# Performance work log

Measured on AMD Instinct MI355X. Metric: run time of the kernel, lower is better.

## Reference

```python
import jax, jax.numpy as jnp
from jax import lax
import numpy as np

D_MODEL = 1024
BATCH = 16
SEQ = 2048
DEPTH = 1
DEC_BATCH = 128
DEC_SEQ = 8
PAST_LEN = 16384

PLE_DIM = 256
D_FF = 2816
NORM_EPS = 1e-6
GDN_HEADS = 4
GDN_DK = 128
GDN_DV = 128
GDN_CONV = 4
GDN_CHUNK = 64
SWA_HEADS = 8
SWA_KV_HEADS = 2
SWA_HD = 64
WINDOW = 128
ROT_DIM = SWA_HD // 4
ROPE_THETA = 500000.0

GDN_QK_W = GDN_HEADS * GDN_DK
GDN_V_W = GDN_HEADS * GDN_DV
GDN_CONV_W = 2 * GDN_QK_W + GDN_V_W
SWA_Q_W = SWA_HEADS * SWA_HD
SWA_KV_W = SWA_KV_HEADS * SWA_HD
MIX_W = GDN_V_W + SWA_Q_W
IN_SIZES = (GDN_CONV_W, GDN_V_W, GDN_HEADS, GDN_HEADS, SWA_Q_W, SWA_KV_W, SWA_KV_W)
IN_W = sum(IN_SIZES)


def rmsnorm(x, g):
    xf = x.astype(jnp.float32)
    xf = xf * lax.rsqrt(jnp.mean(xf * xf, axis=-1, keepdims=True) + NORM_EPS)
    return (xf * g.astype(jnp.float32)).astype(x.dtype)


def swiglu(x, w_gu, w_down):
    gate, up = jnp.split(x @ w_gu, 2, axis=-1)
    return (jax.nn.silu(gate) * up) @ w_down


def l2norm(x):
    return x * lax.rsqrt(jnp.sum(x * x, axis=-1, keepdims=True) + 1e-6)


def causal_conv(x, buf, w):
    T = x.shape[1]
    full = jnp.concatenate([buf.astype(x.dtype), x], axis=1)
    out = full[:, 0:T] * w[0]
    for j in range(1, GDN_CONV):
        out = out + full[:, j:j + T] * w[j]
    return jax.nn.silu(out), full[:, -(GDN_CONV - 1):]


def rope_partial(x, pos):
    half = ROT_DIM // 2
    inv = ROPE_THETA ** (-jnp.arange(half, dtype=jnp.float32) * 2.0 / ROT_DIM)
    ang = pos.astype(jnp.float32)[:, None] * inv[None, :]
    cos = jnp.cos(ang)[None, :, None, :]
    sin = jnp.sin(ang)[None, :, None, :]
    xf = x.astype(jnp.float32)
    x1 = xf[..., :half]
    x2 = xf[..., half:ROT_DIM]
    out = jnp.concatenate([x1 * cos - x2 * sin, x2 * cos + x1 * sin, xf[..., ROT_DIM:]], axis=-1)
    return out.astype(x.dtype)


def sink_softmax(s, mask, sinks):
    s = jnp.where(mask, s, -jnp.inf)
    sk = sinks.astype(jnp.float32).reshape(SWA_KV_HEADS, SWA_HEADS // SWA_KV_HEADS)[:, :, None, None]
    m = jnp.maximum(jnp.max(s, axis=-1, keepdims=True), sk)
    p = jnp.exp(s - m)
    return p / (jnp.sum(p, axis=-1, keepdims=True) + jnp.exp(sk - m))


def swa_prompt(q, k, v, sinks):
    B, T = q.shape[:2]
    G = SWA_HEADS // SWA_KV_HEADS
    NB = T // WINDOW
    qb = q.reshape(B, NB, WINDOW, SWA_KV_HEADS, G, SWA_HD)
    pad = ((0, 0), (WINDOW, 0), (0, 0), (0, 0))
    kp = jnp.pad(k, pad).reshape(B, NB + 1, WINDOW, SWA_KV_HEADS, SWA_HD)
    vp = jnp.pad(v, pad).reshape(B, NB + 1, WINDOW, SWA_KV_HEADS, SWA_HD)
    kk = jnp.concatenate([kp[:, :-1], kp[:, 1:]], axis=2)
    vv = jnp.concatenate([vp[:, :-1], vp[:, 1:]], axis=2)
    s = jnp.einsum('bnqkgd,bnskd->bnkgqs', qb, kk, preferred_element_type=jnp.float32) * (SWA_HD ** -0.5)
    blk = jnp.arange(NB)[:, None] * WINDOW
    qpos = blk + jnp.arange(WINDOW)[None, :]
    kpos = blk - WINDOW + jnp.arange(2 * WINDOW)[None, :]
    diff = qpos[:, :, None] - kpos[:, None, :]
    mask = (diff >= 0) & (diff < WINDOW) & (kpos[:, None, :] >= 0)
    p = sink_softmax(s, mask[:, None, None], sinks)
    o = jnp.einsum('bnkgqs,bnskd->bnqkgd', p.astype(vv.dtype), vv)
    return o.reshape(B, T, SWA_Q_W)


def swa_sample(q, k, v, k_buf, v_buf, sinks):
    B, T = q.shape[:2]
    G = SWA_HEADS // SWA_KV_HEADS
    wb = k_buf.shape[1]
    kk = jnp.concatenate([k_buf.astype(k.dtype), k], axis=1)
    vv = jnp.concatenate([v_buf.astype(v.dtype), v], axis=1)
    qg = q.reshape(B, T, SWA_KV_HEADS, G, SWA_HD)
    s = jnp.einsum('bqkgd,bskd->bkgqs', qg, kk, preferred_element_type=jnp.float32) * (SWA_HD ** -0.5)
    qpos = PAST_LEN + jnp.arange(T)
    kpos = jnp.concatenate([PAST_LEN - wb + jnp.arange(wb), qpos])
    diff = qpos[:, None] - kpos[None, :]
    mask = (diff >= 0) & (diff < WINDOW)
    p = sink_softmax(s, mask, sinks)
    o = jnp.einsum('bkgqs,bskd->bqkgd', p.astype(vv.dtype), vv)
    return o.reshape(B, T, SWA_Q_W), kk[:, -wb:], vv[:, -wb:]


def gated_delta_chunked(q, k, v, g, beta, S0):
    B, T, H, _ = q.shape
    dv = v.shape[-1]
    C = min(GDN_CHUNK, T)
    N = -(-T // C)
    pad = N * C - T

    def prep(x):
        x = jnp.pad(x, [(0, 0), (0, pad)] + [(0, 0)] * (x.ndim - 2))
        x = x.reshape((B, N, C) + x.shape[2:])
        return jnp.moveaxis(x, (1, 3), (0, 2))

    qc, kc, vc, gcs, bc = prep(q), prep(k), prep(v), prep(g), prep(beta)
    gc = jnp.cumsum(gcs, axis=-1)
    tri = jnp.tril(jnp.ones((C, C), bool))
    strict = jnp.tril(jnp.ones((C, C), bool), -1)
    decay = jnp.exp(jnp.where(tri, gc[..., :, None] - gc[..., None, :], -jnp.inf))
    kb = kc * bc[..., None]
    vb = vc * bc[..., None]
    A = jnp.where(strict, jnp.einsum('nbhid,nbhjd->nbhij', kb, kc) * decay, 0.0)
    Tm = A + jnp.eye(C, dtype=A.dtype)
    u = lax.linalg.triangular_solve(Tm, vb, left_side=True, lower=True)
    w = lax.linalg.triangular_solve(Tm, kb * jnp.exp(gc)[..., None], left_side=True, lower=True)
    qk = jnp.einsum('nbhid,nbhjd->nbhij', qc, kc) * decay
    glast = gc[..., -1]
    kdec = kc * jnp.exp(glast[..., None] - gc)[..., None]
    qdec = qc * jnp.exp(gc)[..., None]

    def step(S, xs):
        qd, kd, u_, w_, qk_, gl = xs
        v_new = u_ - jnp.einsum('bhcd,bhde->bhce', w_, S)
        o = jnp.einsum('bhcd,bhde->bhce', qd, S) + jnp.einsum('bhij,bhje->bhie', qk_, v_new)
        S = S * jnp.exp(gl)[..., None, None] + jnp.einsum('bhcd,bhce->bhde', kd, v_new)
        return S, o

    S, o = lax.scan(step, S0, (qdec, kdec, u, w, qk, glast))
    o = jnp.moveaxis(o, (0, 2), (1, 3)).reshape(B, N * C, H, dv)[:, :T]
    return o, S


def layer(x, p, lp, S0, conv_buf, kv_buf, pos0):
    B, T, _ = x.shape
    f32 = jnp.float32
    h = x + 0.5 * swiglu(rmsnorm(x, lp['norm_ffn1']), lp['ffn1_gu'], lp['ffn1_down'])
    n = rmsnorm(h, lp['norm_mix'])
    proj = n @ lp['w_in']
    qkv_pre, z, a, b, q_s, k_s, v_s = jnp.split(proj, np.cumsum(IN_SIZES)[:-1].tolist(), axis=-1)
    qkv, new_conv = causal_conv(qkv_pre, conv_buf, lp['conv_w'])
    qg, kg, vg = jnp.split(qkv.astype(f32), [GDN_QK_W, 2 * GDN_QK_W], axis=-1)
    qg = l2norm(qg.reshape(B, T, GDN_HEADS, GDN_DK)) * (GDN_DK ** -0.5)
    kg = l2norm(kg.reshape(B, T, GDN_HEADS, GDN_DK))
    vg = vg.reshape(B, T, GDN_HEADS, GDN_DV)
    gdec = -jnp.exp(lp['a_log'].astype(f32)) * jax.nn.softplus(a.astype(f32) + lp['dt_bias'].astype(f32))
    beta = jax.nn.sigmoid(b.astype(f32))
    o_g, S_new = gated_delta_chunked(qg, kg, vg, gdec, beta, S0.astype(f32))
    o_g = rmsnorm(o_g, lp['gdn_norm']) * jax.nn.silu(z.reshape(B, T, GDN_HEADS, GDN_DV).astype(f32))
    o_g = o_g.reshape(B, T, GDN_V_W).astype(x.dtype)
    pos = pos0 + jnp.arange(T)
    q_s = rope_partial(q_s.reshape(B, T, SWA_HEADS, SWA_HD), pos)
    k_s = rope_partial(k_s.reshape(B, T, SWA_KV_HEADS, SWA_HD), pos)
    v_s = v_s.reshape(B, T, SWA_KV_HEADS, SWA_HD)
    if kv_buf is None:
        o_s = swa_prompt(q_s, k_s, v_s, lp['sinks'])
        new_k, new_v = k_s[:, -WINDOW:], v_s[:, -WINDOW:]
    else:
        o_s, new_k, new_v = swa_sample(q_s, k_s, v_s, kv_buf[0], kv_buf[1], lp['sinks'])
    h = h + jnp.concatenate([o_g, o_s], axis=-1) @ lp['w_out']
    h = h + 0.5 * swiglu(rmsnorm(h, lp['norm_ffn2']), lp['ffn2_gu'], lp['ffn2_down'])
    h = h + jax.nn.sigmoid(rmsnorm(h, lp['norm_ple']) @ lp['ple_gate']) * (p @ lp['ple_proj'])
    return h, S_new.astype(S0.dtype), new_conv, new_k, new_v


def setup_inputs(seed: int = 0) -> dict:
    key = jax.random.key(seed)
    ks = jax.random.split(key, 32)
    f32 = jnp.float32

    def nrm(k, shape, scale):
        return jax.random.normal(k, shape, f32) * scale

    def gain(k, dim):
        return 1.0 + 0.02 * jax.random.normal(k, (DEPTH, dim), f32)

    wb = min(WINDOW, PAST_LEN)
    return {
        'x_prompt': nrm(ks[0], (BATCH, SEQ, D_MODEL), 1.0),
        'x_sample': nrm(ks[1], (DEC_BATCH, DEC_SEQ, D_MODEL), 1.0),
        'state_gdn': nrm(ks[2], (DEPTH, DEC_BATCH, GDN_HEADS, GDN_DK, GDN_DV), GDN_DK ** -0.5),
        'state_conv': nrm(ks[3], (DEPTH, DEC_BATCH, GDN_CONV - 1, GDN_CONV_W), 1.0),
        'cache_swa_k': nrm(ks[4], (DEPTH, DEC_BATCH, wb, SWA_KV_HEADS, SWA_HD), 1.0),
        'cache_swa_v': nrm(ks[5], (DEPTH, DEC_BATCH, wb, SWA_KV_HEADS, SWA_HD), 1.0),
        'p_prompt': nrm(ks[6], (DEPTH, BATCH, SEQ, PLE_DIM), 1.0),
        'p_sample': nrm(ks[7], (DEPTH, DEC_BATCH, DEC_SEQ, PLE_DIM), 1.0),
        'norm_ffn1': gain(ks[8], D_MODEL),
        'ffn1_gu': nrm(ks[9], (DEPTH, D_MODEL, 2 * D_FF), D_MODEL ** -0.5),
        'ffn1_down': nrm(ks[10], (DEPTH, D_FF, D_MODEL), D_FF ** -0.5),
        'norm_mix': gain(ks[11], D_MODEL),
        'w_in': nrm(ks[12], (DEPTH, D_MODEL, IN_W), D_MODEL ** -0.5),
        'conv_w': nrm(ks[13], (DEPTH, GDN_CONV, GDN_CONV_W), GDN_CONV ** -0.5),
        'a_log': jnp.log(jax.random.uniform(ks[14], (DEPTH, GDN_HEADS), f32, 1.0, 16.0)),
        'dt_bias': nrm(ks[15], (DEPTH, GDN_HEADS), 0.1),
        'gdn_norm': gain(ks[16], GDN_DV),
        'sinks': nrm(ks[17], (DEPTH, SWA_HEADS), 1.0),
        'w_out': nrm(ks[18], (DEPTH, MIX_W, D_MODEL), MIX_W ** -0.5),
        'norm_ffn2': gain(ks[19], D_MODEL),
        'ffn2_gu': nrm(ks[20], (DEPTH, D_MODEL, 2 * D_FF), D_MODEL ** -0.5),
        'ffn2_down': nrm(ks[21], (DEPTH, D_FF, D_MODEL), D_FF ** -0.5),
        'norm_ple': gain(ks[22], D_MODEL),
        'ple_proj': nrm(ks[23], (DEPTH, PLE_DIM, D_MODEL), PLE_DIM ** -0.5),
        'ple_gate': nrm(ks[24], (DEPTH, D_MODEL, D_MODEL), D_MODEL ** -0.5),
        'norm_final': 1.0 + 0.02 * jax.random.normal(ks[25], (D_MODEL,), f32),
    }


def reference(x_prompt, x_sample, state_gdn, state_conv, cache_swa_k, cache_swa_v, p_prompt, p_sample,
              norm_ffn1, ffn1_gu, ffn1_down, norm_mix, w_in, conv_w, a_log, dt_bias, gdn_norm, sinks,
# ... rest of the reference not shown
```

## Files before the change

### kernel.hip

```cpp
#include <hip/hip_runtime.h>
#include <hip/hip_cooperative_groups.h>
#include <cstdio>
#include <cstdint>
namespace cg = cooperative_groups;
namespace pg8 {
#define PG8_LAS __attribute__((address_space(3)))
typedef unsigned short bf16_t;
typedef short bf16x8 __attribute__((ext_vector_type(8)));
typedef float f32x4 __attribute__((ext_vector_type(4)));
typedef unsigned u32x4 __attribute__((ext_vector_type(4)));
constexpr int BM = 256, BK = 64, HALF = 128, HTB = HALF * BK * 2  , STAGE_BYTES = 8 * HTB, NXCD = 8, WGM = 8;

__host__ __device__ __forceinline__ int lds_byte(int r, int c) { const int st = (r >> 4) * 2 + (c >> 5), rr = r & 15, cc = c & 31, ob = rr * 64 + cc * 2; return st * 1024 + (ob ^ (((ob >> 9) & 1) << 5)); }
__host__ __device__ __forceinline__ void stage_rc(int b, int& R, int& C) { const int st = b / 1024, sb = b % 1024, swz = sb ^ (((sb >> 9) & 1) << 5); R = (st >> 1) * 16 + swz / 64; C = (st & 1) * 32 + (swz % 64) / 2; }
__host__ __device__ __forceinline__ int perm32(int rho) { const int n = rho >> 4, i = rho & 15; return 8 * (i >> 2) + 4 * n + (i & 3); }

struct Unit { int pm, pn; };
struct Gemm { const bf16_t* A; const bf16_t* Bt; int M, N, K; };

struct StaticOrder {
    int nM, nN, nwg, G, c;
    __host__ __device__ void init(int M, int N, int G_, int c_) { nM = M / BM; nN = N / BM; nwg = nM * nN; G = G_; c = c_; }
    __host__ __device__ bool next(int i, Unit& u) const {
        const long L = (long)i * G + c; if (L >= nwg) return false;
// ... 362 lines not shown
        if (n0 + n < N) {
            const LAS float* s = scr + (8 * c) * 33 + n;
            u32x4 o; o.x = cvt_pk_bf16(s[0 * 33], s[1 * 33]); o.y = cvt_pk_bf16(s[2 * 33], s[3 * 33]); o.z = cvt_pk_bf16(s[4 * 33], s[5 * 33]); o.w = cvt_pk_bf16(s[6 * 33], s[7 * 33]);
            *(u32x4*)(WT + (size_t)map_row(mode, n0 + n) * K + k0 + 8 * c) = o;
        }
    }
    LDS_WAIT();
}

__device__ __forceinline__ void p0_prologue(CArgs* a, LAS unsigned char* L) {
    const int tid = threadIdx.x, lane = tid & 63, wave = tid >> 6;
    unsigned char* ws = a->ws;
    LAS float* scr = (LAS float*)(L + wave * 16384);
    const int gw = blockIdx.x * 8 + wave, NGW = gridDim.x * 8;
    constexpr int I_GU = 16 * 176, I_D = 44 * 32, I_IN = 16 * 89, I_SQ = 16 * 32, I_PP = 4 * 32;
    constexpr int NITEMS = 2 * I_GU + 2 * I_D + I_IN + 2 * I_SQ + I_PP;
    for (int it = gw; it < NITEMS; it += NGW) {
        int r = it;
        if (r < I_GU) { p0_transpose_item(a->in[9], DM, NGU, a->in[8], (bf16_t*)(ws + WS_GU1), 1, scr, r, lane); continue; } r -= I_GU;
        if (r < I_GU) { p0_transpose_item(a->in[20], DM, NGU, a->in[19], (bf16_t*)(ws + WS_GU2), 1, scr, r, lane); continue; } r -= I_GU;
        if (r < I_D) { p0_transpose_item(a->in[10], DFF, DM, nullptr, (bf16_t*)(ws + WS_D1), 0, scr, r, lane); continue; } r -= I_D;
        if (r < I_D) { p0_transpose_item(a->in[21], DFF, DM, nullptr, (bf16_t*)(ws + WS_D2), 0, scr, r, lane); continue; } r -= I_D;
        if (r < I_IN) { p0_transpose_item(a->in[12], DM, NIN, a->in[11], (bf16_t*)(ws + WS_IN), 2, scr, r, lane); continue; } r -= I_IN;
        if (r < I_SQ) { p0_transpose_item(a->in[18], DM, DM, nullptr, (bf16_t*)(ws + WS_OUT), 0, scr, r, lane); continue; } r -= I_SQ;
        if (r < I_SQ) { p0_transpose_item(a->in[24], DM, DM, a->in[22], (bf16_t*)(ws + WS_PG), 0, scr, r, lane); continue; } r -= I_SQ;
        p0_transpose_item(a->in[23], PLE, DM, nullptr, (bf16_t*)(ws + WS_PPW), 0, scr, r, lane);
    }
    {
        u32x4* z = (u32x4*)(ws + WS_IN + (size_t)NIN * DM * 2);
        const int nz = (NINP - NIN) * DM * 2 / 16;
        for (int i = blockIdx.x * 512 + tid; i < nz; i += gridDim.x * 512) z[i] = (u32x4){0u, 0u, 0u, 0u};
    }
    bf16_t* HB = (bf16_t*)(ws + WS_HB); bf16_t* PB = (bf16_t*)(ws + WS_PB); float* SS = (float*)(ws + WS_SS);
    for (int m = gw; m < M; m += NGW) {
        const float* xr = m < MP ? a->in[0] + (size_t)m * DM : a->in[1] + (size_t)(m - MP) * DM;
        float s = 0.f;
#pragma unroll
        for (int j = 0; j < 4; ++j) {
            const f32x4 v = ((const f32x4*)xr)[lane + 64 * j];
            s += (v[0] * v[0] + v[1] * v[1]) + (v[2] * v[2] + v[3] * v[3]);
            u32x2 w; w.x = cvt_pk_bf16(v[0], v[1]); w.y = cvt_pk_bf16(v[2], v[3]);
            ((u32x2*)(HB + (size_t)m * DM))[lane + 64 * j] = w;
        }
        s = wave_sum(s);
        if (lane == 0) SS[m] = s;
        const float* pr = m < MP ? a->in[6] + (size_t)m * PLE : a->in[7] + (size_t)(m - MP) * PLE;
        const f32x4 pv = ((const f32x4*)pr)[lane];
        u32x2 w; w.x = cvt_pk_bf16(pv[0], pv[1]); w.y = cvt_pk_bf16(pv[2], pv[3]);
        ((u32x2*)(PB + (size_t)m * PLE))[lane] = w;
    }
    for (int i = blockIdx.x * 512 + tid; i < 4 * M; i += gridDim.x * 512) SS[M + i] = 0.f;
    if (blockIdx.x == 0 && tid == 0) *(unsigned*)(ws + WS_CTR) = 0u;
    float* RT = (float*)(ws + WS_ROPE);
    for (int i = blockIdx.x * 512 + tid; i < 2056 * 8; i += gridDim.x * 512) {
        const int idx = i >> 3, f = i & 7;
        const int pos = idx < 2048 ? idx : PAST + (idx - 2048);
        const float inv = powf(500000.0f, -(float)f * 0.125f);
        const float ang = (float)pos * inv;
        const double rev = (double)ang * 0.15915494309189535;
        const float fr = (float)(rev - rint(rev));
        RT[idx * 16 + f] = __builtin_amdgcn_cosf(fr);
        RT[idx * 16 + 8 + f] = __builtin_amdgcn_sinf(fr);
    }
}

__device__ __forceinline__ void p4_mixprep(CArgs* a) {
    const int tid = threadIdx.x, lane = tid & 63, wave = tid >> 6;
    unsigned char* ws = a->ws;
    const bf16_t* PROJ = (const bf16_t*)(ws + WS_PROJ);
    bf16_t* GQ = (bf16_t*)(ws + WS_GQ); bf16_t* GK = (bf16_t*)(ws + WS_GK); bf16_t* GV = (bf16_t*)(ws + WS_GV);
    bf16_t* QS = (bf16_t*)(ws + WS_QS); bf16_t* KS = (bf16_t*)(ws + WS_KS); bf16_t* VS = (bf16_t*)(ws + WS_VS);
    const float* AB = (const float*)(ws + WS_AB); float* GD = (float*)(ws + WS_GD); float* BT = (float*)(ws + WS_BT);
    const float* RT = (const float*)(ws + WS_ROPE);
    const float* state_conv = a->in[3]; const float* conv_w = a->in[13];
    const int gw = blockIdx.x * 8 + wave, NGW = gridDim.x * 8;
    for (int r = gw; r < M; r += NGW) {
        const bool samp = r >= MP;
        int b, t;
        if (!samp) { b = r >> 11; t = r & 2047; } else { b = (r - MP) >> 3; t = (r - MP) & 7; }
        const int T = samp ? TS : TP;
        const bf16_t* prow = PROJ + (size_t)r * NINP;
#pragma unroll
        for (int j = 0; j < 3; ++j) {
            const int ch = j * 512 + lane * 8;
            float acc[8], cur[8];
#pragma unroll
            for (int i = 0; i < 8; ++i) acc[i] = 0.f;
#pragma unroll
            for (int tap = 0; tap < 4; ++tap) {
                const int tt = t - 3 + tap;
                float x[8];
                if (tt >= 0) { const u32x4 raw = *(const u32x4*)(prow - (ptrdiff_t)(3 - tap) * NINP + ch); unpack8(raw, x); }
                else if (samp) {
                    const float* sc = state_conv + ((size_t)b * 3 + (3 + tt)) * 1536 + ch;
                    const f32x4 s0 = *(const f32x4*)sc, s1 = *(const f32x4*)(sc + 4);
                    x[0] = s0[0]; x[1] = s0[1]; x[2] = s0[2]; x[3] = s0[3]; x[4] = s1[0]; x[5] = s1[1]; x[6] = s1[2]; x[7] = s1[3];
                } else {
#pragma unroll
                    for (int i = 0; i < 8; ++i) x[i] = 0.f;
                }
                const f32x4 w0 = *(const f32x4*)(conv_w + tap * 1536 + ch), w1 = *(const f32x4*)(conv_w + tap * 1536 + ch + 4);
                acc[0] += x[0] * w0[0]; acc[1] += x[1] * w0[1]; acc[2] += x[2] * w0[2]; acc[3] += x[3] * w0[3];
                acc[4] += x[4] * w1[0]; acc[5] += x[5] * w1[1]; acc[6] += x[6] * w1[2]; acc[7] += x[7] * w1[3];
                if (tap == 3) {
#pragma unroll
                    for (int i = 0; i < 8; ++i) cur[i] = x[i];
                }
            }
            float ssq = 0.f;
#pragma unroll
            for (int i = 0; i < 8; ++i) { acc[i] = acc[i] * sigmoidf_(acc[i]); ssq += acc[i] * acc[i]; }
            if (j < 2) {
                ssq += __shfl_xor(ssq, 1); ssq += __shfl_xor(ssq, 2); ssq += __shfl_xor(ssq, 4); ssq += __shfl_xor(ssq, 8);
                const float sc = rsqrtf(ssq + 1e-6f) * (j == 0 ? 0.08838834764831845f : 1.0f);
#pragma unroll
                for (int i = 0; i < 8; ++i) acc[i] *= sc;
            }
            bf16_t* dst = (j == 0 ? GQ : (j == 1 ? GK : GV)) + (size_t)r * 512 + lane * 8;
            *(u32x4*)dst = pack8(acc);
            if (t >= T - 3) {
                float* so = a->out + (samp ? O_SCS : O_SCP) + ((size_t)b * 3 + (t - (T - 3))) * 1536 + ch;
                *(f32x4*)so = (f32x4){cur[0], cur[1], cur[2], cur[3]};
                *(f32x4*)(so + 4) = (f32x4){cur[4], cur[5], cur[6], cur[7]};
            }
        }
        if (lane < 4) {
            const float av = AB[(size_t)r * 8 + lane], bv = AB[(size_t)r * 8 + 4 + lane];
            const float sp = av + a->in[15][lane];
            const float softplus = sp > 20.f ? sp : log1pf(expf(sp));
            GD[(size_t)r * 4 + lane] = -expf(a->in[14][lane]) * softplus;
            BT[(size_t)r * 4 + lane] = 1.f / (1.f + expf(-bv));
        }
        const float* rt = RT + (size_t)(samp ? 2048 + t : t) * 16;
        float cs[8], sn[8];
        {
            const f32x4 c0 = *(const f32x4*)rt, c1 = *(const f32x4*)(rt + 4), s0 = *(const f32x4*)(rt + 8), s1 = *(const f32x4*)(rt + 12);
            cs[0] = c0[0]; cs[1] = c0[1]; cs[2] = c0[2]; cs[3] = c0[3]; cs[4] = c1[0]; cs[5] = c1[1]; cs[6] = c1[2]; cs[7] = c1[3];
            sn[0] = s0[0]; sn[1] = s0[1]; sn[2] = s0[2]; sn[3] = s0[3]; sn[4] = s1[0]; sn[5] = s1[1]; sn[6] = s1[2]; sn[7] = s1[3];
        }
        {
            float x[8], o[8];
            unpack8(*(const u32x4*)(prow + 2048 + lane * 8), x);
#pragma unroll
            for (int i = 0; i < 8; ++i) o[i] = __shfl_xor(x[i], 1);
            const int l8 = lane & 7;
            if (l8 == 0) {
#pragma unroll
                for (int i = 0; i < 8; ++i) x[i] = x[i] * cs[i] - o[i] * sn[i];
            } else if (l8 == 1) {
#pragma unroll
                for (int i = 0; i < 8; ++i) x[i] = x[i] * cs[i] + o[i] * sn[i];
            }
#pragma unroll
            for (int i = 0; i < 8; ++i) x[i] *= 0.125f;
            *(u32x4*)(QS + (size_t)r * 512 + lane * 8) = pack8(x);
        }
        {
            const int kl = lane & 15;
            float x[8], o[8];
            unpack8(*(const u32x4*)(prow + 2560 + kl * 8), x);
#pragma unroll
            for (int i = 0; i < 8; ++i) o[i] = __shfl_xor(x[i], 1);
            const int l8 = kl & 7;
            if (l8 == 0) {
#pragma unroll
                for (int i = 0; i < 8; ++i) x[i] = x[i] * cs[i] - o[i] * sn[i];
            } else if (l8 == 1) {
#pragma unroll
                for (int i = 0; i < 8; ++i) x[i] = x[i] * cs[i] + o[i] * sn[i];
            }
            const u32x4 vraw = *(const u32x4*)(prow + 2688 + kl * 8);
            if (lane < 16) {
                *(u32x4*)(KS + (size_t)r * 128 + kl * 8) = pack8(x);
                *(u32x4*)(VS + (size_t)r * 128 + kl * 8) = vraw;
                const int crow = samp ? 120 + t : t - (TP - 128);
                if (crow >= 0) {
                    float v[8]; unpack8(vraw, v);
                    float* ck = a->out + (samp ? O_CKS : O_CKP) + ((size_t)b * 128 + crow) * 128 + kl * 8;
                    float* cv = a->out + (samp ? O_CVS : O_CVP) + ((size_t)b * 128 + crow) * 128 + kl * 8;
                    *(f32x4*)ck = (f32x4){x[0], x[1], x[2], x[3]}; *(f32x4*)(ck + 4) = (f32x4){x[4], x[5], x[6], x[7]};
                    *(f32x4*)cv = (f32x4){v[0], v[1], v[2], v[3]}; *(f32x4*)(cv + 4) = (f32x4){v[4], v[5], v[6], v[7]};
                }
            }
        }
        if (samp) {
            for (int e = lane; e < 15 * 32; e += 64) {
                const int j = t * 15 + (e >> 5), c4 = (e & 31) * 4;
                const size_t d = ((size_t)b * 128 + j) * 128 + c4, s = ((size_t)b * 128 + j + 8) * 128 + c4;
                *(f32x4*)(a->out + O_CKS + d) = *(const f32x4*)(a->in[4] + s);
                *(f32x4*)(a->out + O_CVS + d) = *(const f32x4*)(a->in[5] + s);
            }
        }
    }
}

__device__ __forceinline__ void gdn_item(CArgs* a, LAS unsigned char* L, int item, bool samp) {
    const int tid = threadIdx.x;
    unsigned char* ws = a->ws;
    const bf16_t* GQ = (const bf16_t*)(ws + WS_GQ); const bf16_t* GK = (const bf16_t*)(ws + WS_GK); const bf16_t* GV = (const bf16_t*)(ws + WS_GV);
    const float* GD = (const float*)(ws + WS_GD); const float* BT = (const float*)(ws + WS_BT);
    unsigned char* PROJb = ws + WS_PROJ;
    const int b = item >> 4, h = (item >> 2) & 3, qd = item & 3;
    const int row0 = samp ? MP + b * TS : b * TP, T = samp ? TS : TP;
    const float* S0 = samp ? a->in[2] + (size_t)(b * 4 + h) * 16384 : nullptr;
    float* Sout = a->out + (samp ? O_SGS : O_SGP) + (size_t)(b * 4 + h) * 16384;
    const int cl = tid >> 4, part = tid & 15;
    LAS float* kb = (LAS float*)L;
    LAS float* qb = kb + 32 * 128;
    LAS float* vb = qb + 32 * 128;
    LAS float* ob = vb + 32 * 32;
    LAS float* eg = ob + 32 * 32;
    LAS float* bt = eg + 32;
    LAS float* sb = bt + 32;
    __syncthreads();
    float S[8];
    if (S0) {
        const int dk = tid >> 2, c8 = (tid & 3) * 8;
        const f32x4 s0 = *(const f32x4*)(S0 + (size_t)dk * 128 + qd * 32 + c8), s1 = *(const f32x4*)(S0 + (size_t)dk * 128 + qd * 32 + c8 + 4);
#pragma unroll
        for (int i = 0; i < 4; ++i) { sb[dk * 33 + c8 + i] = s0[i]; sb[dk * 33 + c8 + 4 + i] = s1[i]; }
        __syncthreads();
#pragma unroll
        for (int i = 0; i < 8; ++i) S[i] = sb[(part * 8 + i) * 33 + cl];
// ... 85 lines not shown
    }
#pragma unroll 2
    for (int jj = 0; jj < 8; ++jj) {
        const int e = t2 + 256 * jj, row = e >> 5, ch = e & 31;
        const bf16_t* src = (ch < 16 ? GV : (const bf16_t*)GK) + (size_t)(r0 + row) * 512 + h * 128 + (ch & 15) * 8;
        *(LAS u32x4*)(STG + row * 512 + ch * 16) = *(const u32x4*)src;
    }
    __syncthreads();
    bf16x8 aK[4], aQ[4];
    {
        const size_t o_ = (size_t)(r0 + 16 * w + fr) * 512 + h * 128 + fq * 8;
#pragma unroll
        for (int ks = 0; ks < 4; ++ks) { aK[ks] = *(const bf16x8*)(GK + o_ + ks * 32); aQ[ks] = *(const bf16x8*)(GQ + o_ + ks * 32); }
    }
    f32x4 qkd[4];
#pragma unroll
    for (int n = 0; n < 4; ++n) {
        bf16x8 bK[4];
        const size_t o_ = (size_t)(r0 + 16 * n + fr) * 512 + h * 128 + fq * 8;
#pragma unroll
        for (int ks = 0; ks < 4; ++ks) bK[ks] = *(const bf16x8*)(GK + o_ + ks * 32);
        f32x4 kk = {0.f, 0.f, 0.f, 0.f}, qk = {0.f, 0.f, 0.f, 0.f};
#pragma unroll
        for (int ks = 0; ks < 4; ++ks) { kk = MFMA16(aK[ks], bK[ks], kk); qk = MFMA16(aQ[ks], bK[ks], qk); }
        const int j = 16 * n + fr; const float gj = gcs[j];
#pragma unroll
        for (int r = 0; r < 4; ++r) {
            const int i = 16 * w + 4 * fq + r;
            const float d = (i >= j) ? __expf(gcs[i] - gj) : 0.f;
            Af[i * 64 + j] = (i > j) ? bts[i] * kk[r] * d : 0.f;
            qkd[n][r] = qk[r] * d;
        }
    }
#pragma unroll 1
    for (int jj = 0; jj < 4; ++jj) {
        const int e = t2 + 256 * jj, tok = e >> 4, ch = (e & 15) * 8;
        float x[8]; unpack8(*(const u32x4*)(GQ + (size_t)(r0 + tok) * 512 + h * 128 + ch), x);
        const float sc = egc[tok];
#pragma unroll
        for (int i = 0; i < 8; ++i) x[i] *= sc;
        *(u32x4*)((bf16_t*)(PROJb + (size_t)(r0 + tok) * (NINP * 2)) + 2048 + h * 128 + ch) = pack8(x);
    }
    const bool isU = t2 < 128; const int col = t2 & 127;
    float cv[64], x[64];
#pragma unroll
    for (int i = 0; i < 64; ++i) cv[i] = bf2f(*(const LAS bf16_t*)(STG + i * 512 + t2 * 2));
    asm volatile("s_waitcnt vmcnt(0)" ::: "memory");
    __syncthreads();
#pragma unroll
    for (int n = 0; n < 4; ++n)
#pragma unroll
        for (int r = 0; r < 4; ++r) {
            const int i = 16 * w + 4 * fq + r, j = 16 * n + fr;
            GQ[(size_t)(r0 + (i >> 1)) * 512 + h * 128 + (i & 1) * 64 + j] = (bf16_t)(cvt_pk_bf16(qkd[n][r], 0.f) & 0xffffu);
        }
    if (!isU) {
        bf16_t* dst = GK + (size_t)(r0 + (col >> 1)) * 512 + h * 128 + (col & 1) * 64;
#pragma unroll
        for (int jj = 0; jj < 8; ++jj) {
            float y[8];
#pragma unroll
            for (int i = 0; i < 8; ++i) y[i] = cv[8 * jj + i] * ekd[8 * jj + i];
            *(u32x4*)(dst + 8 * jj) = pack8(y);
        }
    }
    {
        const float um = isU ? 1.f : 0.f, km = 1.f - um;
// ... 330 lines not shown
            }
        }
    }
}

__device__ __forceinline__ void p5b_finalize(CArgs* a) {
    const int tid = threadIdx.x, lane = tid & 63, wave = tid >> 6;
    unsigned char* ws = a->ws;
    const unsigned char* PROJb = ws + WS_PROJ; bf16_t* MIX = (bf16_t*)(ws + WS_MIX);
    const int gw = blockIdx.x * 8 + wave, NGW = gridDim.x * 8;
    const float* gn = a->in[16] + (lane & 15) * 8;
    const f32x4 g0 = *(const f32x4*)gn, g1 = *(const f32x4*)(gn + 4);
    for (int r = MP + gw; r < M; r += NGW) {
        const float* og = (const float*)(PROJb + (size_t)r * (NINP * 2)) + lane * 8;
        const f32x4 o0 = *(const f32x4*)og, o1 = *(const f32x4*)(og + 4);
        float z[8]; unpack8(*(const u32x4*)((const bf16_t*)(PROJb + (size_t)r * (NINP * 2)) + 1536 + lane * 8), z);
        float ssq = (o0[0] * o0[0] + o0[1] * o0[1]) + (o0[2] * o0[2] + o0[3] * o0[3]) + (o1[0] * o1[0] + o1[1] * o1[1]) + (o1[2] * o1[2] + o1[3] * o1[3]);
        ssq += __shfl_xor(ssq, 1); ssq += __shfl_xor(ssq, 2); ssq += __shfl_xor(ssq, 4); ssq += __shfl_xor(ssq, 8);
        const float rs = rsqrtf(ssq * (1.f / 128.f) + EPS);
        float x[8];
#pragma unroll
        for (int i = 0; i < 4; ++i) { x[i] = o0[i] * rs * g0[i] * (z[i] * sigmoidf_(z[i])); x[4 + i] = o1[i] * rs * g1[i] * (z[4 + i] * sigmoidf_(z[4 + i])); }
        *(u32x4*)(MIX + (size_t)r * 1024 + lane * 8) = pack8(x);
    }
}

__device__ __forceinline__ void p10_final(CArgs* a) {
    const int tid = threadIdx.x, lane = tid & 63, wave = tid >> 6;
    const float* SS5 = (const float*)(a->ws + WS_SS) + 4 * (size_t)M;
    const int gw = blockIdx.x * 8 + wave, NGW = gridDim.x * 8;
    f32x4 g[4];
#pragma unroll
    for (int j = 0; j < 4; ++j) g[j] = ((const f32x4*)a->in[25])[lane + 64 * j];
    for (int r = gw; r < M; r += NGW) {
        const float rs = rsqrtf(SS5[r] * (1.f / DM) + EPS);
        f32x4* y = (f32x4*)(a->out + O_Y + (size_t)r * DM);
#pragma unroll
        for (int j = 0; j < 4; ++j) { const f32x4 v = y[lane + 64 * j]; y[lane + 64 * j] = v * rs * g[j]; }
    }
}

#define XB_TMO      128
#define XB_XCNT(j)  (256  + 64 * (j))
#define XB_XSUB(j)  (1280 + 64 * (j))
#define XB_XGEN(j)  (2304 + 64 * (j))
#define XB_TOP      3328
#define XB_TOPGEN   3392
#define XCD_BAR_WORDS 3456
#define XB_SPIN_CAP (1u << 18)

__device__ __forceinline__ unsigned xb_ld(unsigned* p)              { return __hip_atomic_load(p, __ATOMIC_RELAXED, __HIP_MEMORY_SCOPE_AGENT); }
__device__ __forceinline__ unsigned xb_add(unsigned* p, unsigned v) { return __hip_atomic_fetch_add(p, v, __ATOMIC_RELAXED, __HIP_MEMORY_SCOPE_AGENT); }
__device__ __forceinline__ unsigned xb_xcc_id() { return (unsigned)__builtin_amdgcn_s_getreg((3 << 11) | 20) & 0xFu; }
#define XB_SPIN(cond, bar) do { unsigned _sp = 0; while (cond) { __builtin_amdgcn_s_sleep(1); \
    if ((++_sp & 255u) == 0u) { if (xb_ld(&(bar)[XB_TMO])) break; if (_sp > XB_SPIN_CAP) { atomicAdd(&(bar)[XB_TMO], 1u); break; } } } } while (0)

struct XcdBarrier {
    unsigned* bar; unsigned x;
    volatile LAS unsigned* st;
};

__device__ __forceinline__ XcdBarrier xcd_barrier_post(unsigned* bar, volatile LAS unsigned* st) {
    XcdBarrier b; b.bar = bar; b.x = xb_xcc_id(); b.st = st;
    if (threadIdx.x == 0) (void)xb_add(&bar[XB_XCNT(b.x)], 1u);
    return b;
}
__device__ __forceinline__ void xcd_barrier_complete(unsigned* bar, unsigned x, unsigned& nloc, unsigned& nx) {
    const unsigned G = gridDim.x * gridDim.y * gridDim.z;
    unsigned sum, cnt, mine, sp = 0u;
    for (;;) {
        sum = 0u; cnt = 0u; mine = 0u;
// ... 88 lines not shown
        LAS unsigned* wq = (LAS unsigned*)(L + LDS_WQ);
        const int nitems = (nded ? 0 : 64) + 2048 + 1280;
        for (;;) {
            __syncthreads();
            if (threadIdx.x == 0) *wq = __hip_atomic_fetch_add(ctr, 1u, __ATOMIC_RELAXED, __HIP_MEMORY_SCOPE_AGENT);
            __syncthreads();
            int it = (int)*wq;
            if (it >= nitems) break;
            if (!nded) { if (it < 64) { gdn_chunk_scan(a, L, it); continue; } it -= 64; }
            if (it < 1280) swa_item_mfma(a, L, it);
            else gdn_item(a, L, it - 1280, true);
        }
    } SEAM(6);
    if (IN(7)) { PH_ARGS(); p5b_finalize(a); } SEAM(7);
    if (IN(8)) {
        PH_ARGS(); float* SS = (float*)(ws + WS_SS); float* HF = a->out + O_Y;
        pg8::Gemm g{(const bf16_t*)(ws + WS_MIX), (const bf16_t*)(ws + WS_OUT), M, DM, DM}; pg8::StaticOrder S; S.init(M, DM, G, bid);
        EpiResid E{HF, HF + (size_t)MP * DM, HF, (bf16_t*)(ws + WS_HB), SS + 2 * M, 1.0f};
        pg8::gemm_phase<EpiResid, pg8::StaticOrder, true, true>(L, g, S, E);
    } SEAM(8);
    if (IN(9)) {
        PH_ARGS(); float* SS = (float*)(ws + WS_SS);
        pg8::Gemm g{(const bf16_t*)(ws + WS_HB), (const bf16_t*)(ws + WS_GU2), M, NGU, DM}; pg8::StaticOrder S; S.init(M, NGU, G, bid);
        EpiSwiglu E{(bf16_t*)(ws + WS_ACT), SS + 2 * M};
        pg8::gemm_phase<EpiSwiglu, pg8::StaticOrder, true, true>(L, g, S, E);
    } SEAM(9);
    if (IN(10)) {
        {
            PH_ARGS(); float* SS = (float*)(ws + WS_SS); float* HF = a->out + O_Y;
            pg8::Gemm g{(const bf16_t*)(ws + WS_ACT), (const bf16_t*)(ws + WS_D2), M, DM, DFF}; pg8::StaticOrder S; S.init(M, DM, G, bid);
            EpiResid E{HF, HF + (size_t)MP * DM, HF, (bf16_t*)(ws + WS_HB), SS + 3 * M, 0.5f};
            pg8::gemm_phase<EpiResid, pg8::StaticOrder, true, true>(L, g, S, E);
        }
        {
            PH_ARGS();
            int kple = PLE; asm volatile("" : "+s"(kple)); kple = __builtin_amdgcn_readfirstlane(kple);
            pg8::Gemm g{(const bf16_t*)(ws + WS_PB), (const bf16_t*)(ws + WS_PPW), M, DM, kple}; pg8::StaticOrder S; S.init(M, DM, G, bid);
            EpiPlain E{(bf16_t*)(ws + WS_PP)};
            pg8::gemm_phase<EpiPlain, pg8::StaticOrder, true, true>(L, g, S, E);
        }
    } SEAM(10);
    if (IN(11)) {
        PH_ARGS(); float* SS = (float*)(ws + WS_SS);
        pg8::Gemm g{(const bf16_t*)(ws + WS_HB), (const bf16_t*)(ws + WS_PG), M, DM, DM}; pg8::StaticOrder S; S.init(M, DM, G, bid);
        EpiGate E{a->out + O_Y, (const bf16_t*)(ws + WS_PP), SS + 3 * M, SS + 4 * M};
        pg8::gemm_phase<EpiGate, pg8::StaticOrder, true, true>(L, g, S, E);
    } SEAM(11);
    if (IN(12)) { PH_ARGS(); p10_final(a); }
#undef IN
#undef SEAM
#undef PH_ARGS
}

#ifndef MK_LAUNCHES
#define MK_LAUNCHES 1
#endif
extern "C" void kernel_launch(void* const* d_in, const int* in_sizes, int n_in, void* d_out, int out_size, void* d_ws, size_t ws_size, hipStream_t stream) {
    static int grid = 0;
    if (grid == 0) {
        if (n_in != 26 || (size_t)out_size != O_END || ws_size < WS_END) {
            fprintf(stderr, "kernel_launch: unexpected shapes: n_in %d out %d ws %zu (need out %zu, ws >= %zu)\n", n_in, out_size, ws_size, (size_t)O_END, (size_t)WS_END);
            grid = -1; return;
        }
        int dev = 0, cus = 0, per_cu = 0;
        hipGetDevice(&dev);
        hipDeviceGetAttribute(&cus, hipDeviceAttributeMultiprocessorCount, dev);
        if (hipFuncSetAttribute((const void*)mk_fwd, hipFuncAttributeMaxDynamicSharedMemorySize, LDS_BYTES) != hipSuccess) { fprintf(stderr, "kernel_launch: hipFuncSetAttribute failed\n"); grid = -1; return; }
        if (hipOccupancyMaxActiveBlocksPerMultiprocessor(&per_cu, (const void*)mk_fwd, 512, LDS_BYTES) != hipSuccess || per_cu < 1) { fprintf(stderr, "kernel_launch: occupancy query gave %d\n", per_cu); per_cu = 1; }
        (void)hipGetLastError();
        grid = cus * per_cu;
// ... 20 lines not shown
```

Before: 2.644 ms.

## Batch mixprep rows, unroll prep/final loops, rebalance PLE GEMM away from heavy blocks

The mixprep phase now has each wave process a 4-token group for one conv channel block, or for the q/k/v rotary part. It loads the seven overlapping conv input rows once instead of reloading taps per token and reduces the per-row conv weight loads. The prep and final-norm loops handle two rows per iteration so loads are issued before the dependent arithmetic. A GDN loop is fully unrolled. The PLE projection GEMM skips the first 16 blocks when the grid is 256, on the assumption that those blocks carry extra work. This changes the work split and adds register pressure.

```diff
diff --git a/kernel.hip b/kernel.hip
--- a/kernel.hip
+++ b/kernel.hip
@@ -418,22 +418,37 @@
         for (int i = blockIdx.x * 512 + tid; i < nz; i += gridDim.x * 512) z[i] = (u32x4){0u, 0u, 0u, 0u};
     }
     bf16_t* HB = (bf16_t*)(ws + WS_HB); bf16_t* PB = (bf16_t*)(ws + WS_PB); float* SS = (float*)(ws + WS_SS);
-    for (int m = gw; m < M; m += NGW) {
-        const float* xr = m < MP ? a->in[0] + (size_t)m * DM : a->in[1] + (size_t)(m - MP) * DM;
-        float s = 0.f;
-#pragma unroll
-        for (int j = 0; j < 4; ++j) {
-            const f32x4 v = ((const f32x4*)xr)[lane + 64 * j];
-            s += (v[0] * v[0] + v[1] * v[1]) + (v[2] * v[2] + v[3] * v[3]);
-            u32x2 w; w.x = cvt_pk_bf16(v[0], v[1]); w.y = cvt_pk_bf16(v[2], v[3]);
-            ((u32x2*)(HB + (size_t)m * DM))[lane + 64 * j] = w;
-        }
-        s = wave_sum(s);
-        if (lane == 0) SS[m] = s;
-        const float* pr = m < MP ? a->in[6] + (size_t)m * PLE : a->in[7] + (size_t)(m - MP) * PLE;
-        const f32x4 pv = ((const f32x4*)pr)[lane];
-        u32x2 w; w.x = cvt_pk_bf16(pv[0], pv[1]); w.y = cvt_pk_bf16(pv[2], pv[3]);
-        ((u32x2*)(PB + (size_t)m * PLE))[lane] = w;
+    for (int m0 = gw; m0 < M; m0 += 2 * NGW) {
+        f32x4 xv[2][4], pv[2];
+#pragma unroll
+        for (int u = 0; u < 2; ++u) {
+            const int m = m0 + u * NGW;
+            if (m < M) {
+                const float* xr = m < MP ? a->in[0] + (size_t)m * DM : a->in[1] + (size_t)(m - MP) * DM;
+                const float* pr = m < MP ? a->in[6] + (size_t)m * PLE : a->in[7] + (size_t)(m - MP) * PLE;
+#pragma unroll
+                for (int j = 0; j < 4; ++j) xv[u][j] = ((const f32x4*)xr)[lane + 64 * j];
+                pv[u] = ((const f32x4*)pr)[lane];
+            }
+        }
+#pragma unroll
+        for (int u = 0; u < 2; ++u) {
+            const int m = m0 + u * NGW;
+            if (m < M) {
+                float s_ = 0.f;
+#pragma unroll
+                for (int j = 0; j < 4; ++j) {
+                    const f32x4 v = xv[u][j];
+                    s_ += (v[0] * v[0] + v[1] * v[1]) + (v[2] * v[2] + v[3] * v[3]);
+                    u32x2 w; w.x = cvt_pk_bf16(v[0], v[1]); w.y = cvt_pk_bf16(v[2], v[3]);
+                    ((u32x2*)(HB + (size_t)m * DM))[lane + 64 * j] = w;
+                }
+                s_ = wave_sum(s_);
+                if (lane == 0) SS[m] = s_;
+                u32x2 w; w.x = cvt_pk_bf16(pv[u][0], pv[u][1]); w.y = cvt_pk_bf16(pv[u][2], pv[u][3]);
+                ((u32x2*)(PB + (size_t)m * PLE))[lane] = w;
+            }
+        }
     }
     for (int i = blockIdx.x * 512 + tid; i < 4 * M; i += gridDim.x * 512) SS[M + i] = 0.f;
     if (blockIdx.x == 0 && tid == 0) *(unsigned*)(ws + WS_CTR) = 0u;
@@ -454,111 +469,119 @@
     const int tid = threadIdx.x, lane = tid & 63, wave = tid >> 6;
     unsigned char* ws = a->ws;
     const bf16_t* PROJ = (const bf16_t*)(ws + WS_PROJ);
-    bf16_t* GQ = (bf16_t*)(ws + WS_GQ); bf16_t* GK = (bf16_t*)(ws + WS_GK); bf16_t* GV = (bf16_t*)(ws + WS_GV);
     bf16_t* QS = (bf16_t*)(ws + WS_QS); bf16_t* KS = (bf16_t*)(ws + WS_KS); bf16_t* VS = (bf16_t*)(ws + WS_VS);
     const float* AB = (const float*)(ws + WS_AB); float* GD = (float*)(ws + WS_GD); float* BT = (float*)(ws + WS_BT);
     const float* RT = (const float*)(ws + WS_ROPE);
     const float* state_conv = a->in[3]; const float* conv_w = a->in[13];
     const int gw = blockIdx.x * 8 + wave, NGW = gridDim.x * 8;
-    for (int r = gw; r < M; r += NGW) {
+    for (int it = gw; it < M; it += NGW) {
+        const int g = it >> 2, j = it & 3, r = 4 * g;
         const bool samp = r >= MP;
-        int b, t;
-        if (!samp) { b = r >> 11; t = r & 2047; } else { b = (r - MP) >> 3; t = (r - MP) & 7; }
+        int b, t0;
+        if (!samp) { b = r >> 11; t0 = r & 2047; } else { b = (r - MP) >> 3; t0 = (r - MP) & 7; }
         const int T = samp ? TS : TP;
         const bf16_t* prow = PROJ + (size_t)r * NINP;
-#pragma unroll
-        for (int j = 0; j < 3; ++j) {
+        if (j < 3) {
             const int ch = j * 512 + lane * 8;
-            float acc[8], cur[8];
-#pragma unroll
-            for (int i = 0; i < 8; ++i) acc[i] = 0.f;
-#pragma unroll
-            for (int tap = 0; tap < 4; ++tap) {
-                const int tt = t - 3 + tap;
-                float x[8];
-                if (tt >= 0) { const u32x4 raw = *(const u32x4*)(prow - (ptrdiff_t)(3 - tap) * NINP + ch); unpack8(raw, x); }
+            u32x4 xr[7]; f32x4 wv[4][2];
+#pragma unroll
+            for (int u = 0; u < 7; ++u) {
+                const int tt = t0 - 3 + u;
+                xr[u] = (u32x4){0u, 0u, 0u, 0u};
+                if (tt >= 0) xr[u] = *(const u32x4*)(prow + (ptrdiff_t)(u - 3) * NINP + ch);
                 else if (samp) {
                     const float* sc = state_conv + ((size_t)b * 3 + (3 + tt)) * 1536 + ch;
                     const f32x4 s0 = *(const f32x4*)sc, s1 = *(const f32x4*)(sc + 4);
-                    x[0] = s0[0]; x[1] = s0[1]; x[2] = s0[2]; x[3] = s0[3]; x[4] = s1[0]; x[5] = s1[1]; x[6] = s1[2]; x[7] = s1[3];
-                } else {
-#pragma unroll
-                    for (int i = 0; i < 8; ++i) x[i] = 0.f;
+                    xr[u].x = cvt_pk_bf16(s0[0], s0[1]); xr[u].y = cvt_pk_bf16(s0[2], s0[3]); xr[u].z = cvt_pk_bf16(s1[0], s1[1]); xr[u].w = cvt_pk_bf16(s1[2], s1[3]);
                 }
-                const f32x4 w0 = *(const f32x4*)(conv_w + tap * 1536 + ch), w1 = *(const f32x4*)(conv_w + tap * 1536 + ch + 4);
-                acc[0] += x[0] * w0[0]; acc[1] += x[1] * w0[1]; acc[2] += x[2] * w0[2]; acc[3] += x[3] * w0[3];
-                acc[4] += x[4] * w1[0]; acc[5] += x[5] * w1[1]; acc[6] += x[6] * w1[2]; acc[7] += x[7] * w1[3];
-                if (tap == 3) {
-#pragma unroll
-                    for (int i = 0; i < 8; ++i) cur[i] = x[i];
+            }
+#pragma unroll
+            for (int tap = 0; tap < 4; ++tap) { wv[tap][0] = *(const f32x4*)(conv_w + tap * 1536 + ch); wv[tap][1] = *(const f32x4*)(conv_w + tap * 1536 + ch + 4); }
+            float acc[4][8];
+#pragma unroll
+            for (int i = 0; i < 4; ++i)
+#pragma unroll
+                for (int e = 0; e < 8; ++e) acc[i][e] = 0.f;
+#pragma unroll
+            for (int u = 0; u < 7; ++u) {
+                float x[8]; unpack8(xr[u], x);
+#pragma unroll
+                for (int i = 0; i < 4; ++i) {
+                    const int tap = u - i;
+                    if (tap >= 0 && tap < 4) {
+#pragma unroll
+                        for (int e = 0; e < 4; ++e) { acc[i][e] += x[e] * wv[tap][0][e]; acc[i][4 + e] += x[4 + e] * wv[tap][1][e]; }
+                    }
                 }
             }
-            float ssq = 0.f;
-#pragma unroll
-            for (int i = 0; i < 8; ++i) { acc[i] = acc[i] * sigmoidf_(acc[i]); ssq += acc[i] * acc[i]; }
-            if (j < 2) {
-                ssq += __shfl_xor(ssq, 1); ssq += __shfl_xor(ssq, 2); ssq += __shfl_xor(ssq, 4); ssq += __shfl_xor(ssq, 8);
-                const float sc = rsqrtf(ssq + 1e-6f) * (j == 0 ? 0.08838834764831845f : 1.0f);
-#pragma unroll
-                for (int i = 0; i < 8; ++i) acc[i] *= sc;
-            }
-            bf16_t* dst = (j == 0 ? GQ : (j == 1 ? GK : GV)) + (size_t)r * 512 + lane * 8;
-            *(u32x4*)dst = pack8(acc);
-            if (t >= T - 3) {
-                float* so = a->out + (samp ? O_SCS : O_SCP) + ((size_t)b * 3 + (t - (T - 3))) * 1536 + ch;
-                *(f32x4*)so = (f32x4){cur[0], cur[1], cur[2], cur[3]};
-                *(f32x4*)(so + 4) = (f32x4){cur[4], cur[5], cur[6], cur[7]};
-            }
-        }
-        if (lane < 4) {
-            const float av = AB[(size_t)r * 8 + lane], bv = AB[(size_t)r * 8 + 4 + lane];
-            const float sp = av + a->in[15][lane];
-            const float softplus = sp > 20.f ? sp : log1pf(expf(sp));
-            GD[(size_t)r * 4 + lane] = -expf(a->in[14][lane]) * softplus;
-            BT[(size_t)r * 4 + lane] = 1.f / (1.f + expf(-bv));
-        }
-        const float* rt = RT + (size_t)(samp ? 2048 + t : t) * 16;
-        float cs[8], sn[8];
-        {
-            const f32x4 c0 = *(const f32x4*)rt, c1 = *(const f32x4*)(rt + 4), s0 = *(const f32x4*)(rt + 8), s1 = *(const f32x4*)(rt + 12);
-            cs[0] = c0[0]; cs[1] = c0[1]; cs[2] = c0[2]; cs[3] = c0[3]; cs[4] = c1[0]; cs[5] = c1[1]; cs[6] = c1[2]; cs[7] = c1[3];
-            sn[0] = s0[0]; sn[1] = s0[1]; sn[2] = s0[2]; sn[3] = s0[3]; sn[4] = s1[0]; sn[5] = s1[1]; sn[6] = s1[2]; sn[7] = s1[3];
-        }
-        {
-            float x[8], o[8];
-            unpack8(*(const u32x4*)(prow + 2048 + lane * 8), x);
-#pragma unroll
-            for (int i = 0; i < 8; ++i) o[i] = __shfl_xor(x[i], 1);
+            bf16_t* dstb = (bf16_t*)(ws + (j == 0 ? WS_GQ : (j == 1 ? WS_GK : WS_GV)));
+#pragma unroll
+            for (int i = 0; i < 4; ++i) {
+                float ssq = 0.f;
+#pragma unroll
+                for (int e = 0; e < 8; ++e) { acc[i][e] = acc[i][e] * sigmoidf_(acc[i][e]); ssq += acc[i][e] * acc[i][e]; }
+                if (j < 2) {
+                    ssq = reduce16(ssq);
+                    const float sc = rsqrtf(ssq + 1e-6f) * (j == 0 ? 0.08838834764831845f : 1.0f);
+#pragma unroll
+                    for (int e = 0; e < 8; ++e) acc[i][e] *= sc;
+                }
+                *(u32x4*)(dstb + (size_t)(r + i) * 512 + lane * 8) = pack8(acc[i]);
+                const int t = t0 + i;
+                if (t >= T - 3) {
+                    float x[8]; unpack8(xr[i + 3], x);
+                    float* so = a->out + (samp ? O_SCS : O_SCP) + ((size_t)b * 3 + (t - (T - 3))) * 1536 + ch;
+                    *(f32x4*)so = (f32x4){x[0], x[1], x[2], x[3]};
+                    *(f32x4*)(so + 4) = (f32x4){x[4], x[5], x[6], x[7]};
+                }
+            }
+        } else {
+            const int tk = lane >> 4, kl = lane & 15;
+            u32x4 qx[4];
+#pragma unroll
+            for (int i = 0; i < 4; ++i) qx[i] = *(const u32x4*)(prow + (size_t)i * NINP + 2048 + lane * 8);
+            const u32x4 kraw = *(const u32x4*)(prow + (size_t)tk * NINP + 2560 + kl * 8);
+            const u32x4 vraw = *(const u32x4*)(prow + (size_t)tk * NINP + 2688 + kl * 8);
+            const int ridx0 = samp ? 2048 + t0 : t0;
+            if (lane < 16) {
+                const int i = lane >> 2, hh = lane & 3;
+                const float av = AB[(size_t)(r + i) * 8 + hh], bv = AB[(size_t)(r + i) * 8 + 4 + hh];
+                const float sp = av + a->in[15][hh];
+                const float softplus = sp > 20.f ? sp : log1pf(expf(sp));
+                GD[(size_t)(r + i) * 4 + hh] = -expf(a->in[14][hh]) * softplus;
+                BT[(size_t)(r + i) * 4 + hh] = 1.f / (1.f + expf(-bv));
+            }
             const int l8 = lane & 7;
-            if (l8 == 0) {
-#pragma unroll
-                for (int i = 0; i < 8; ++i) x[i] = x[i] * cs[i] - o[i] * sn[i];
-            } else if (l8 == 1) {
-#pragma unroll
-                for (int i = 0; i < 8; ++i) x[i] = x[i] * cs[i] + o[i] * sn[i];
-            }
-#pragma unroll
-            for (int i = 0; i < 8; ++i) x[i] *= 0.125f;
-            *(u32x4*)(QS + (size_t)r * 512 + lane * 8) = pack8(x);
-        }
-        {
-            const int kl = lane & 15;
-            float x[8], o[8];
-            unpack8(*(const u32x4*)(prow + 2560 + kl * 8), x);
-#pragma unroll
-            for (int i = 0; i < 8; ++i) o[i] = __shfl_xor(x[i], 1);
-            const int l8 = kl & 7;
-            if (l8 == 0) {
-#pragma unroll
-                for (int i = 0; i < 8; ++i) x[i] = x[i] * cs[i] - o[i] * sn[i];
-            } else if (l8 == 1) {
-#pragma unroll
-                for (int i = 0; i < 8; ++i) x[i] = x[i] * cs[i] + o[i] * sn[i];
-            }
-            const u32x4 vraw = *(const u32x4*)(prow + 2688 + kl * 8);
-            if (lane < 16) {
-                *(u32x4*)(KS + (size_t)r * 128 + kl * 8) = pack8(x);
-                *(u32x4*)(VS + (size_t)r * 128 + kl * 8) = vraw;
+            const float sgn = l8 == 0 ? -1.f : 1.f;
+#pragma unroll
+            for (int i = 0; i < 4; ++i) {
+                const float* rt = RT + (size_t)(ridx0 + i) * 16;
+                const f32x4 c0 = *(const f32x4*)rt, c1 = *(const f32x4*)(rt + 4), s0 = *(const f32x4*)(rt + 8), s1 = *(const f32x4*)(rt + 12);
+                float x[8], o[8]; unpack8(qx[i], x);
+#pragma unroll
+                for (int e = 0; e < 8; ++e) o[e] = __shfl_xor(x[e], 1);
+                if (l8 < 2) {
+#pragma unroll
+                    for (int e = 0; e < 4; ++e) { x[e] = x[e] * c0[e] + sgn * o[e] * s0[e]; x[4 + e] = x[4 + e] * c1[e] + sgn * o[4 + e] * s1[e]; }
+                }
+#pragma unroll
+                for (int e = 0; e < 8; ++e) x[e] *= 0.125f;
+                *(u32x4*)(QS + (size_t)(r + i) * 512 + lane * 8) = pack8(x);
+            }
+            {
+                const float* rt = RT + (size_t)(ridx0 + tk) * 16;
+                const f32x4 c0 = *(const f32x4*)rt, c1 = *(const f32x4*)(rt + 4), s0 = *(const f32x4*)(rt + 8), s1 = *(const f32x4*)(rt + 12);
+                float x[8], o[8]; unpack8(kraw, x);
+#pragma unroll
+                for (int e = 0; e < 8; ++e) o[e] = __shfl_xor(x[e], 1);
+                if ((kl & 7) < 2) {
+                    const float sg = (kl & 7) == 0 ? -1.f : 1.f;
+#pragma unroll
+                    for (int e = 0; e < 4; ++e) { x[e] = x[e] * c0[e] + sg * o[e] * s0[e]; x[4 + e] = x[4 + e] * c1[e] + sg * o[4 + e] * s1[e]; }
+                }
+                *(u32x4*)(KS + (size_t)(r + tk) * 128 + kl * 8) = pack8(x);
+                *(u32x4*)(VS + (size_t)(r + tk) * 128 + kl * 8) = vraw;
+                const int t = t0 + tk;
                 const int crow = samp ? 120 + t : t - (TP - 128);
                 if (crow >= 0) {
                     float v[8]; unpack8(vraw, v);
@@ -568,13 +591,13 @@
                     *(f32x4*)cv = (f32x4){v[0], v[1], v[2], v[3]}; *(f32x4*)(cv + 4) = (f32x4){v[4], v[5], v[6], v[7]};
                 }
             }
-        }
-        if (samp) {
-            for (int e = lane; e < 15 * 32; e += 64) {
-                const int j = t * 15 + (e >> 5), c4 = (e & 31) * 4;
-                const size_t d = ((size_t)b * 128 + j) * 128 + c4, s = ((size_t)b * 128 + j + 8) * 128 + c4;
-                *(f32x4*)(a->out + O_CKS + d) = *(const f32x4*)(a->in[4] + s);
-                *(f32x4*)(a->out + O_CVS + d) = *(const f32x4*)(a->in[5] + s);
+            if (samp) {
+                for (int e = lane; e < 60 * 32; e += 64) {
+                    const int jrow = t0 * 15 + (e >> 5), c4 = (e & 31) * 4;
+                    const size_t d = ((size_t)b * 128 + jrow) * 128 + c4, sidx = ((size_t)b * 128 + jrow + 8) * 128 + c4;
+                    *(f32x4*)(a->out + O_CKS + d) = *(const f32x4*)(a->in[4] + sidx);
+                    *(f32x4*)(a->out + O_CVS + d) = *(const f32x4*)(a->in[5] + sidx);
+                }
             }
         }
     }
@@ -726,7 +749,7 @@
             qkd[n][r] = qk[r] * d;
         }
     }
-#pragma unroll 1
+#pragma unroll
     for (int jj = 0; jj < 4; ++jj) {
         const int e = t2 + 256 * jj, tok = e >> 4, ch = (e & 15) * 8;
         float x[8]; unpack8(*(const u32x4*)(GQ + (size_t)(r0 + tok) * 512 + h * 128 + ch), x);
@@ -1123,11 +1146,27 @@
     f32x4 g[4];
 #pragma unroll
     for (int j = 0; j < 4; ++j) g[j] = ((const f32x4*)a->in[25])[lane + 64 * j];
-    for (int r = gw; r < M; r += NGW) {
-        const float rs = rsqrtf(SS5[r] * (1.f / DM) + EPS);
-        f32x4* y = (f32x4*)(a->out + O_Y + (size_t)r * DM);
-#pragma unroll
-        for (int j = 0; j < 4; ++j) { const f32x4 v = y[lane + 64 * j]; y[lane + 64 * j] = v * rs * g[j]; }
+    for (int r0 = gw; r0 < M; r0 += 2 * NGW) {
+        f32x4 v[2][4]; float rs[2];
+#pragma unroll
+        for (int u = 0; u < 2; ++u) {
+            const int r = r0 + u * NGW;
+            if (r < M) {
+                rs[u] = rsqrtf(SS5[r] * (1.f / DM) + EPS);
+                const f32x4* y = (const f32x4*)(a->out + O_Y + (size_t)r * DM);
+#pragma unroll
+                for (int j = 0; j < 4; ++j) v[u][j] = y[lane + 64 * j];
+            }
+        }
+#pragma unroll
+        for (int u = 0; u < 2; ++u) {
+            const int r = r0 + u * NGW;
+            if (r < M) {
+                f32x4* y = (f32x4*)(a->out + O_Y + (size_t)r * DM);
+#pragma unroll
+                for (int j = 0; j < 4; ++j) y[lane + 64 * j] = v[u][j] * rs[u] * g[j];
+            }
+        }
     }
 }
 
@@ -1282,10 +1321,11 @@
             EpiResid E{HF, HF + (size_t)MP * DM, HF, (bf16_t*)(ws + WS_HB), SS + 3 * M, 0.5f};
             pg8::gemm_phase<EpiResid, pg8::StaticOrder, true, true>(L, g, S, E);
         }
-        {
+        const int nheavy = (G == 256) ? 16 : 0;
+        if (bid >= nheavy) {
             PH_ARGS();
             int kple = PLE; asm volatile("" : "+s"(kple)); kple = __builtin_amdgcn_readfirstlane(kple);
-            pg8::Gemm g{(const bf16_t*)(ws + WS_PB), (const bf16_t*)(ws + WS_PPW), M, DM, kple}; pg8::StaticOrder S; S.init(M, DM, G, bid);
+            pg8::Gemm g{(const bf16_t*)(ws + WS_PB), (const bf16_t*)(ws + WS_PPW), M, DM, kple}; pg8::StaticOrder S; S.init(M, DM, G - nheavy, bid - nheavy);
             EpiPlain E{(bf16_t*)(ws + WS_PP)};
             pg8::gemm_phase<EpiPlain, pg8::StaticOrder, true, true>(L, g, S, E);
         }
```

Result: faster. 2.536 ms (-4.1%).
